# Optimization experiments

Hardware: AMD Instinct MI355X
Metric: run time of the kernel (lower is better)

Reference implementation:

```python
import jax, jax.numpy as jnp
from jax import lax
import numpy as np


D_MODEL = 1024
BATCH = 2
SEQ = 16384
DEPTH = 4
DEC_BATCH = 16
DEC_SEQ = 2048

MLA_HEADS = D_MODEL // 128
QK_NOPE_DIM = 64
QK_ROPE_DIM = 32
V_HEAD_DIM = 64
Q_LORA_RANK = D_MODEL // 4
KV_LORA_RANK = D_MODEL // 8
ROPE_THETA = 10000.0
Q_BLOCK = 128
MLA_OUT = MLA_HEADS * V_HEAD_DIM
POOL_GROUPS = 4
POOL_GROUP_DIM = D_MODEL // 16
POOL_WINDOWS = (2, 4, 8, 16)
POOL_WIDTH = POOL_GROUPS * POOL_GROUP_DIM
MLSTM_HEADS = 4
MLSTM_HEAD_DIM = D_MODEL // 16
MLSTM_WIDTH = MLSTM_HEADS * MLSTM_HEAD_DIM
MLSTM_CHUNK = 128
N_GATES = 4 * MLSTM_HEADS
NEG_BIG = -1e30
MIX_WIDTH = MLA_OUT + POOL_WIDTH + MLSTM_WIDTH
IN_WIDTHS = (Q_LORA_RANK, KV_LORA_RANK, QK_ROPE_DIM, POOL_WIDTH,
             MLSTM_WIDTH, MLSTM_WIDTH, MLSTM_WIDTH, MLSTM_WIDTH, N_GATES)
IN_WIDTH = sum(IN_WIDTHS)
IN_SPLITS = tuple(int(v) for v in np.cumsum(IN_WIDTHS)[:-1])
D_FF = -(-8 * D_MODEL // (3 * 256)) * 256
DEEPNORM_ALPHA = (2 * DEPTH) ** 0.25
DEEPNORM_BETA = (8 * DEPTH) ** -0.25
LN_EPS = 1e-5


def layer_norm(x, g, b):
    xf = x.astype(jnp.float32)
    mu = xf.mean(-1, keepdims=True)
    var = jnp.square(xf - mu).mean(-1, keepdims=True)
    return ((xf - mu) * lax.rsqrt(var + LN_EPS) * g + b).astype(x.dtype)


def rms_norm(x, g):
    xf = x.astype(jnp.float32)
    return (xf * lax.rsqrt(jnp.square(xf).mean(-1, keepdims=True) + LN_EPS) * g).astype(x.dtype)


def rope_tables(seq_len):
    inv = 1.0 / (ROPE_THETA ** (jnp.arange(0, QK_ROPE_DIM, 2, dtype=jnp.float32) / QK_ROPE_DIM))
    ang = jnp.arange(seq_len, dtype=jnp.float32)[:, None] * inv[None, :]
    return jnp.cos(ang), jnp.sin(ang)


def apply_rope(x, cos, sin):
    xf = x.astype(jnp.float32)
    half = QK_ROPE_DIM // 2
    x1, x2 = xf[..., :half], xf[..., half:]
    return jnp.concatenate([x1 * cos - x2 * sin, x2 * cos + x1 * sin], axis=-1).astype(x.dtype)


def mla_mix(c_q, c_kv, k_rope, q_norm_g, w_uq, kv_norm_g, w_ukv):
    B, S, _ = c_q.shape
    q = jnp.einsum('bsr,rn->bsn', rms_norm(c_q, q_norm_g), w_uq).reshape(
        B, S, MLA_HEADS, QK_NOPE_DIM + QK_ROPE_DIM)
    kv = jnp.einsum('bsr,rn->bsn', rms_norm(c_kv, kv_norm_g), w_ukv).reshape(
        B, S, MLA_HEADS, QK_NOPE_DIM + V_HEAD_DIM)
    k_nope, v = kv[..., :QK_NOPE_DIM], kv[..., QK_NOPE_DIM:]
    cos, sin = rope_tables(S)
    q_rope = apply_rope(q[..., QK_NOPE_DIM:], cos[:, None, :], sin[:, None, :])
    k_rope = apply_rope(k_rope, cos, sin)
    q = jnp.concatenate([q[..., :QK_NOPE_DIM], q_rope], axis=-1)
    k = jnp.concatenate(
        [k_nope, jnp.broadcast_to(k_rope[:, :, None, :], (B, S, MLA_HEADS, QK_ROPE_DIM))], axis=-1)
    scale = (QK_NOPE_DIM + QK_ROPE_DIM) ** -0.5
    q_blocks = q.reshape(B, S // Q_BLOCK, Q_BLOCK, MLA_HEADS, -1).transpose(1, 0, 2, 3, 4)

    def attend(q_blk):
        s = jnp.einsum('bqhd,bkhd->bhqk', q_blk, k, preferred_element_type=jnp.float32) * scale
        p = jax.nn.softmax(s, axis=-1).astype(v.dtype)
        return jnp.einsum('bhqk,bkhd->bqhd', p, v)

    o = lax.map(attend, q_blocks)
    return o.transpose(1, 0, 2, 3, 4).reshape(B, S, MLA_OUT)


def pool_mix(xp, w_pool, pool_scale):
    B, S, _ = xp.shape
    xf = xp.astype(jnp.float32)
    cs = jnp.concatenate([jnp.zeros((B, 1, POOL_WIDTH), jnp.float32), jnp.cumsum(xf, axis=1)], axis=1)
    t = jnp.arange(S)
    outs = []
    for g, w in enumerate(POOL_WINDOWS):
        lo = jnp.clip(t - w // 2, 0, S)
        hi = jnp.clip(t + w // 2, 0, S)
        sl = slice(g * POOL_GROUP_DIM, (g + 1) * POOL_GROUP_DIM)
        csg = cs[:, :, sl]
        win_sum = jnp.take(csg, hi, axis=1) - jnp.take(csg, lo, axis=1)
        cnt = (hi - lo).astype(jnp.float32)[None, :, None]
        outs.append(win_sum / cnt - xf[:, :, sl])
    y = jnp.stack(outs, axis=2).astype(xp.dtype)
    y = jnp.einsum('bsgc,gcd->bsgd', y, w_pool).reshape(B, S, POOL_WIDTH)
    return y * pool_scale


def mlstm_chunk_scan(q, k, v, i_pre, f_pre):
    B, H, S, D = q.shape
    L = MLSTM_CHUNK
    NC = S // L

    def to_chunks(a):
        return jnp.moveaxis(a.reshape(B, H, NC, L, *a.shape[3:]), 2, 0)

    logf = jax.nn.log_sigmoid(f_pre)
    lower = jnp.tril(jnp.ones((L, L), dtype=bool))

    def step(carry, inp):
        C, n, m = carry
        qc, kc, vc, ic, fc = inp
        b = jnp.cumsum(fc, axis=-1)
        d_mat = jnp.where(lower, b[..., :, None] - b[..., None, :] + ic[..., None, :], NEG_BIG)
        m_inter = b + m[..., None]
        m_j = jnp.maximum(m_inter, d_mat.max(-1))
        w_intra = jnp.exp(d_mat - m_j[..., None])
        w_inter = jnp.exp(m_inter - m_j)
        scores = jnp.einsum('bhjd,bhsd->bhjs', qc, kc) * w_intra
        num = (w_inter[..., None] * jnp.einsum('bhjk,bhkv->bhjv', qc, C)
               + jnp.einsum('bhjs,bhsv->bhjv', scores, vc))
        den = w_inter * jnp.einsum('bhjk,bhk->bhj', qc, n) + scores.sum(-1)
        h = num / jnp.maximum(jnp.abs(den), jnp.exp(-m_j))[..., None]
        b_last = b[..., -1]
        g = b_last[..., None] - b + ic
        m_new = jnp.maximum(b_last + m, g.max(-1))
        decay = jnp.exp(b_last + m - m_new)
        w_s = jnp.exp(g - m_new[..., None])
        C_new = decay[..., None, None] * C + jnp.einsum('bhs,bhsk,bhsv->bhkv', w_s, kc, vc)
        n_new = decay[..., None] * n + jnp.einsum('bhs,bhsk->bhk', w_s, kc)
        return (C_new, n_new, m_new), h

    init = (jnp.zeros((B, H, D, D), jnp.float32), jnp.zeros((B, H, D), jnp.float32),
            jnp.zeros((B, H), jnp.float32))
    _, h = lax.scan(step, init, (to_chunks(q), to_chunks(k), to_chunks(v),
                                 to_chunks(i_pre), to_chunks(logf)))
    return jnp.moveaxis(h, 0, 2).reshape(B, H, S, D)


def mlstm_mix(q, k, v, o_pre, gates, gate_bias, norm_g):
    B, S, _ = q.shape

    def heads(a):
        return a.astype(jnp.float32).reshape(B, S, MLSTM_HEADS, MLSTM_HEAD_DIM).transpose(0, 2, 1, 3)

    qh, kh, vh = heads(q), heads(k) * MLSTM_HEAD_DIM ** -0.5, heads(v)
    g = (gates.astype(jnp.float32) + gate_bias.astype(jnp.float32)).reshape(
        B, S, 4, MLSTM_HEADS).transpose(2, 0, 3, 1)
    h_fwd = mlstm_chunk_scan(qh, kh, vh, g[0], g[1])
    flip = lambda a: jnp.flip(a, axis=2)
    h_bwd = flip(mlstm_chunk_scan(flip(qh), flip(kh), flip(vh), flip(g[2]), flip(g[3])))
    h = h_fwd + h_bwd
    mu = h.mean(-1, keepdims=True)
    var = jnp.square(h - mu).mean(-1, keepdims=True)
    h = ((h - mu) * lax.rsqrt(var + LN_EPS)).transpose(0, 2, 1, 3).reshape(B, S, MLSTM_WIDTH) * norm_g
    return (jax.nn.sigmoid(o_pre.astype(jnp.float32)) * h).astype(q.dtype)


def encoder_layer(x, w_in, q_norm_g, w_uq, kv_norm_g, w_ukv, w_pool, pool_scale,
                  mlstm_gate_bias, mlstm_norm_g, w_out, ln1_g, ln1_b,
                  w_gate, w_up, w_down, ln2_g, ln2_b):
    proj = jnp.einsum('bsd,dn->bsn', x, w_in)
    c_q, c_kv, k_rope, x_pool, q_m, k_m, v_m, o_m, gates = jnp.split(proj, IN_SPLITS, axis=-1)
    y_mla = mla_mix(c_q, c_kv, k_rope, q_norm_g, w_uq, kv_norm_g, w_ukv)
    y_pool = pool_mix(x_pool, w_pool, pool_scale).astype(x.dtype)
    y_mlstm = mlstm_mix(q_m, k_m, v_m, o_m, gates, mlstm_gate_bias, mlstm_norm_g)
    mix = jnp.einsum('bsm,md->bsd', jnp.concatenate([y_mla, y_pool, y_mlstm], axis=-1), w_out)
    x = layer_norm(DEEPNORM_ALPHA * x + mix, ln1_g, ln1_b)
    hid = jax.nn.silu(jnp.einsum('bsd,df->bsf', x, w_gate)) * jnp.einsum('bsd,df->bsf', x, w_up)
    ffn = jnp.einsum('bsf,fd->bsd', hid, w_down)
    return layer_norm(DEEPNORM_ALPHA * x + ffn, ln2_g, ln2_b)


def setup_inputs(seed: int = 0) -> dict:
    key = jax.random.key(seed)
    ks = jax.random.split(key, 24)

    def nrm(k, shape, scale):
        return jax.random.normal(k, shape, jnp.float32) * scale

    x_prompt = nrm(ks[0], (BATCH, SEQ, D_MODEL), 1.0)
    x_sample = nrm(ks[1], (DEC_BATCH, DEC_SEQ, D_MODEL), 1.0)
    ln_in_g = 1.0 + nrm(ks[2], (D_MODEL,), 0.02)
    ln_in_b = nrm(ks[3], (D_MODEL,), 0.02)
    w_in = nrm(ks[4], (DEPTH, D_MODEL, IN_WIDTH), D_MODEL ** -0.5)
    q_norm_g = 1.0 + nrm(ks[5], (DEPTH, Q_LORA_RANK), 0.02)
    w_uq = nrm(ks[6], (DEPTH, Q_LORA_RANK, MLA_HEADS * (QK_NOPE_DIM + QK_ROPE_DIM)), Q_LORA_RANK ** -0.5)
    kv_norm_g = 1.0 + nrm(ks[7], (DEPTH, KV_LORA_RANK), 0.02)
    w_ukv = nrm(ks[8], (DEPTH, KV_LORA_RANK, MLA_HEADS * (QK_NOPE_DIM + V_HEAD_DIM)), KV_LORA_RANK ** -0.5)
    w_pool = nrm(ks[9], (DEPTH, POOL_GROUPS, POOL_GROUP_DIM, POOL_GROUP_DIM), POOL_GROUP_DIM ** -0.5)
    pool_scale = 1.0 + nrm(ks[10], (DEPTH, POOL_WIDTH), 0.02)
    i_bias = nrm(ks[11], (DEPTH, 2, MLSTM_HEADS), 0.1)
    f_bias = jnp.linspace(3.0, 6.0, MLSTM_HEADS, dtype=jnp.float32)[None, None, :] + nrm(
        ks[12], (DEPTH, 2, MLSTM_HEADS), 0.1)
# ... rest of the reference not shown
```

## Files before the change

kernel.hip:

```cpp
#include <hip/hip_runtime.h>
#include <hip/hip_cooperative_groups.h>
#include <stdint.h>
#include <stdio.h>
namespace cg = cooperative_groups;

#ifndef REP_P1
#define REP_P1 1
#endif
#ifndef REP_P3
#define REP_P3 1
#endif
#ifndef REP_LN
#define REP_LN 1
#endif
#ifndef ONE_LAUNCH
#define ONE_LAUNCH 1
#endif

typedef unsigned short bf16_t;
typedef short bf16x8 __attribute__((ext_vector_type(8)));
typedef float f32x16 __attribute__((ext_vector_type(16)));
typedef float f32x4 __attribute__((ext_vector_type(4)));
typedef float f32x2 __attribute__((ext_vector_type(2)));
typedef unsigned u32x4 __attribute__((ext_vector_type(4)));
// ... 171 lines not shown
  const int tid = otid(), lane = tid & 63, wid = tid >> 6, wm = wid >> 2, wn = wid & 3, r32 = lane & 31, hi = lane >> 5;
  LAS3 unsigned char* lds = (LAS3 unsigned char*)smem;
  const int rowl = wid * 8 + (lane >> 3), gch = (lane & 7) ^ ((rowl >> 1) & 7);
  const bf16_t* pa = A + (size_t)(m0 + rowl) * lda + gch * 8;
  const bf16_t* pb = Bt + (size_t)(n0 + rowl) * K + gch * 8;
  const size_t sa = (size_t)64 * lda, sb = (size_t)64 * K;
  const unsigned wbase = (unsigned)__builtin_amdgcn_readfirstlane(wid * 1024);
#define G_DMA(buf, k0) do { _Pragma("unroll") for (int j_ = 0; j_ < 4; ++j_) { \
    __builtin_amdgcn_global_load_lds((const unsigned*)(pa + j_ * sa + (k0)), (LAS3 unsigned*)(lds + (buf) * 32768 + j_ * 8192 + wbase), 16, 0, 0); \
    __builtin_amdgcn_global_load_lds((const unsigned*)(pb + j_ * sb + (k0)), (LAS3 unsigned*)(lds + 65536 + (buf) * 32768 + j_ * 8192 + wbase), 16, 0, 0); } } while (0)
  f32x16 acc[2][4];
#pragma unroll
  for (int a = 0; a < 2; ++a)
#pragma unroll
    for (int b = 0; b < 4; ++b) acc[a][b] = f32x16{};
  G_DMA(0, 0);
  asm volatile("s_waitcnt vmcnt(0)" ::: "memory");
  __syncthreads();
  const int nk = K >> 6;
  const int swz = (r32 >> 1) & 7;
  int koff[4];
#pragma unroll
  for (int kk = 0; kk < 4; ++kk) koff[kk] = ((kk * 2 + hi) ^ swz) * 16;
  const int aoff = (wm * 128 + r32) * 128, boff = 65536 + (wn * 64 + r32) * 128;
  for (int t = 0; t < nk; ++t) {
    const int buf = t & 1;
    if (t + 1 < nk) G_DMA(buf ^ 1, (t + 1) * 64);
    const LAS3 unsigned char* as = lds + buf * 32768 + aoff; const LAS3 unsigned char* bs = lds + buf * 32768 + boff;
    bf16x8 af[2][4], bfr[2][2];
#define G_LDF(S, KK) do { _Pragma("unroll") for (int mt = 0; mt < 4; ++mt) af[S][mt] = *(const LAS3 bf16x8*)(as + mt * 4096 + koff[KK]); \
      _Pragma("unroll") for (int nt = 0; nt < 2; ++nt) bfr[S][nt] = *(const LAS3 bf16x8*)(bs + nt * 4096 + koff[KK]); } while (0)
    G_LDF(0, 0);
#pragma unroll
    for (int kk = 0; kk < 4; ++kk) {
      if (kk < 3) G_LDF((kk + 1) & 1, kk + 1);
      __builtin_amdgcn_sched_barrier(0);
#pragma unroll
      for (int nt = 0; nt < 2; ++nt)
#pragma unroll
        for (int mt = 0; mt < 4; ++mt) acc[nt][mt] = MFMA32(bfr[kk & 1][nt], af[kk & 1][mt], acc[nt][mt]);
      __builtin_amdgcn_sched_barrier(0);
    }
#undef G_LDF
    asm volatile("s_waitcnt vmcnt(0)" ::: "memory");
    __syncthreads();
  }
#undef G_DMA
  epi(acc, m0, n0, wm, wn, r32, hi);
}

struct EpiInProj {
  bf16_t* proj; float* gates; char* smem;
  __device__ __forceinline__ void operator()(const f32x16 (&acc)[2][4], int m0, int n0, int wm, int wn, int r32, int hi) const {
    const int lane = r32 + 32 * hi, wid = wm * 4 + wn;
    bf16_t* wl = (bf16_t*)smem + wid * (32 * 72);
    const int c = lane & 7, rq = lane >> 3;
#pragma unroll
    for (int mt = 0; mt < 4; ++mt) {
      const int m = m0 + wm * 128 + mt * 32 + r32;
#pragma unroll
      for (int nt = 0; nt < 2; ++nt)
#pragma unroll
        for (int g = 0; g < 4; ++g) {
          const int nb = n0 + wn * 64 + nt * 32 + g * 8 + hi * 4;
          const f32x16& a = acc[nt][mt];
          u32x2 w = {pk2(a[4 * g], a[4 * g + 1]), pk2(a[4 * g + 2], a[4 * g + 3])};
          *(u32x2*)(wl + r32 * 72 + nt * 32 + g * 8 + hi * 4) = w;
          if (nb >= C_G && nb < INW) { f32x4 v = {a[4 * g], a[4 * g + 1], a[4 * g + 2], a[4 * g + 3]}; *(f32x4*)(gates + (size_t)m * 16 + (nb - C_G)) = v; }
        }
      asm volatile("s_waitcnt lgkmcnt(0)" ::: "memory");
#pragma unroll
      for (int i = 0; i < 4; ++i) {
        const int rr = rq + 8 * i;
        const u32x4 v = *(const u32x4*)(wl + rr * 72 + c * 8);
        *(u32x4*)(proj + (size_t)(m0 + wm * 128 + mt * 32 + rr) * NPROJ + n0 + wn * 64 + c * 8) = v;
      }
      asm volatile("s_waitcnt lgkmcnt(0)" ::: "memory");
    }
    __syncthreads();
  }
};

struct EpiQUp {
  bf16_t* Q; const float* rs; const f32x2* rope; int smask;
  __device__ __forceinline__ void operator()(const f32x16 (&acc)[2][4], int m0, int n0, int wm, int wn, int r32, int hi) const {
#pragma unroll
    for (int mt = 0; mt < 4; ++mt) {
      const int ml = wm * 128 + mt * 32 + r32, m = m0 + ml; const float r = rs[ml]; const int pos = m & smask;
#pragma unroll
      for (int nt = 0; nt < 2; ++nt) {
        const int nb0 = n0 + wn * 64 + nt * 32; const int t32 = nb0 >> 5; const bool isrope = (t32 % 3) == 2;
        float v[16];
#pragma unroll
        for (int k = 0; k < 16; ++k) v[k] = acc[nt][mt][k] * r;
        if (isrope) {
#pragma unroll
          for (int g = 0; g < 2; ++g)
#pragma unroll
            for (int i = 0; i < 4; ++i) {
              const int dd = 8 * g + 4 * hi + i; const f32x2 cs = rope[pos * 16 + dd];
              const float x1 = v[4 * g + i], x2 = v[4 * g + i + 8];
              v[4 * g + i] = x1 * cs[0] - x2 * cs[1]; v[4 * g + i + 8] = x2 * cs[0] + x1 * cs[1];
            }
        }
#pragma unroll
        for (int g = 0; g < 4; ++g) { u32x2 w = {pk2(v[4 * g], v[4 * g + 1]), pk2(v[4 * g + 2], v[4 * g + 3])}; *(u32x2*)(Q + (size_t)m * 768 + nb0 + g * 8 + hi * 4) = w; }
      }
    }
  }
};

struct EpiKVUp {
  bf16_t* Kn; bf16_t* Vt; const float* rs; int S, slog, smask;
  __device__ __forceinline__ void operator()(const f32x16 (&acc)[2][4], int m0, int n0, int wm, int wn, int r32, int hi) const {
#pragma unroll
    for (int mt = 0; mt < 4; ++mt) {
      const int ml = wm * 128 + mt * 32 + r32, m = m0 + ml; const float r = rs[ml]; const int pos = m & smask, b = m >> slog;
#pragma unroll
      for (int nt = 0; nt < 2; ++nt) {
        const int nb0 = n0 + wn * 64 + nt * 32; const int head = nb0 >> 7, d0 = nb0 & 127;
        if (d0 < 64) {
#pragma unroll
          for (int g = 0; g < 4; ++g) { const f32x16& a = acc[nt][mt];
            u32x2 w = {pk2(a[4 * g] * r, a[4 * g + 1] * r), pk2(a[4 * g + 2] * r, a[4 * g + 3] * r)};
            *(u32x2*)(Kn + (size_t)m * 512 + head * 64 + d0 + g * 8 + hi * 4) = w; }
        } else {
#pragma unroll
          for (int k = 0; k < 16; ++k) { const int dv = d0 - 64 + 8 * (k >> 2) + 4 * hi + (k & 3);
            Vt[((size_t)(b * 8 + head) * 64 + dv) * S + pos] = f2bf(acc[nt][mt][k] * r); }
        }
      }
    }
  }
};

struct EpiResid {
  float* x; char* smem;
  __device__ __forceinline__ void operator()(const f32x16 (&acc)[2][4], int m0, int n0, int wm, int wn, int r32, int hi) const {
    const int lane = r32 + 32 * hi, wid = wm * 4 + wn;
    float* wl = (float*)smem + wid * (32 * 68);
    const int c = lane & 15, rq = lane >> 4;
    float* xb = x + (size_t)(m0 + wm * 128 + rq) * 1024 + n0 + wn * 64 + c * 4;
    f32x4 xc[8], xn[8];
#pragma unroll
    for (int i = 0; i < 8; ++i) xc[i] = *(const f32x4*)(xb + (size_t)(4 * i) * 1024);
#pragma unroll
    for (int mt = 0; mt < 4; ++mt) {
      if (mt < 3) {
#pragma unroll
        for (int i = 0; i < 8; ++i) xn[i] = *(const f32x4*)(xb + (size_t)((mt + 1) * 32 + 4 * i) * 1024);
      }
#pragma unroll
      for (int nt = 0; nt < 2; ++nt)
#pragma unroll
        for (int g = 0; g < 4; ++g) { const f32x16& a = acc[nt][mt];
          f32x4 v = {a[4 * g], a[4 * g + 1], a[4 * g + 2], a[4 * g + 3]};
          *(f32x4*)(wl + r32 * 68 + nt * 32 + g * 8 + hi * 4) = v; }
      asm volatile("s_waitcnt lgkmcnt(0)" ::: "memory");
      f32x4 ov[8];
#pragma unroll
      for (int i = 0; i < 8; ++i) { const f32x4 a = *(const f32x4*)(wl + (rq + 4 * i) * 68 + c * 4); ov[i] = xc[i] * DN_ALPHA + a; }
#pragma unroll
      for (int i = 0; i < 8; ++i) *(f32x4*)(xb + (size_t)(mt * 32 + 4 * i) * 1024) = ov[i];
      asm volatile("s_waitcnt lgkmcnt(0)" ::: "memory");
#pragma unroll
      for (int i = 0; i < 8; ++i) xc[i] = xn[i];
    }
    __syncthreads();
  }
};

struct EpiGU {
  bf16_t* hid; char* smem;
  __device__ __forceinline__ void operator()(const f32x16 (&acc)[2][4], int m0, int n0, int wm, int wn, int r32, int hi) const {
    const int hb = (n0 + wn * 64) >> 1;
    const int lane = r32 + 32 * hi, wid = wm * 4 + wn;
    bf16_t* wl = (bf16_t*)smem + wid * (32 * 40);
    const int c = lane & 3, rq = lane >> 2;
#pragma unroll
    for (int mt = 0; mt < 4; ++mt) {
#pragma unroll
      for (int g = 0; g < 4; ++g) {
        float o[4];
#pragma unroll
        for (int i = 0; i < 4; ++i) { const float gt = acc[0][mt][4 * g + i], up = acc[1][mt][4 * g + i]; o[i] = gt * up * __builtin_amdgcn_rcpf(1.f + __builtin_amdgcn_exp2f(-1.4426950408889634f * gt)); }
        u32x2 w = {pk2(o[0], o[1]), pk2(o[2], o[3])};
        *(u32x2*)(wl + r32 * 40 + g * 8 + hi * 4) = w;
      }
      asm volatile("s_waitcnt lgkmcnt(0)" ::: "memory");
#pragma unroll
      for (int i = 0; i < 2; ++i) {
        const int rr = rq + 16 * i;
        const u32x4 v = *(const u32x4*)(wl + rr * 40 + c * 8);
        *(u32x4*)(hid + (size_t)(m0 + wm * 128 + mt * 32 + rr) * DFF + hb + c * 8) = v;
      }
      asm volatile("s_waitcnt lgkmcnt(0)" ::: "memory");
    }
    __syncthreads();
  }
};

namespace pg8 {
#define PG8_LAS __attribute__((address_space(3)))
typedef unsigned short bf16_t;
typedef short bf16x8 __attribute__((ext_vector_type(8)));
typedef float f32x4 __attribute__((ext_vector_type(4)));
typedef unsigned u32x4 __attribute__((ext_vector_type(4)));
constexpr int BM = 256, BK = 64, HALF = 128, HTB = HALF * BK * 2  , STAGE_BYTES = 8 * HTB, NXCD = 8, WGM = 8;

__host__ __device__ __forceinline__ int lds_byte(int r, int c) { const int st = (r >> 4) * 2 + (c >> 5), rr = r & 15, cc = c & 31, ob = rr * 64 + cc * 2; return st * 1024 + (ob ^ (((ob >> 9) & 1) << 5)); }
__host__ __device__ __forceinline__ void stage_rc(int b, int& R, int& C) { const int st = b / 1024, sb = b % 1024, swz = sb ^ (((sb >> 9) & 1) << 5); R = (st >> 1) * 16 + swz / 64; C = (st & 1) * 32 + (swz % 64) / 2; }
__host__ __device__ __forceinline__ int perm32(int rho) { const int n = rho >> 4, i = rho & 15; return 8 * (i >> 2) + 4 * n + (i & 3); }

struct Unit { int pm, pn; };
// ... 232 lines not shown
#ifndef A_SKEW
#define A_SKEW 1
#endif
    if (A_SKEW > 0 && wid >= 4) __builtin_amdgcn_s_sleep(A_SKEW);
    f32x16 p0, p1;
    bf16x8 vf[8];
    { const bf16_t* kb = Ks + buf * A_KBUF + r32 * A_KS + hi * 8;
      bf16x8 kf[12];
#pragma unroll
      for (int d0 = 0; d0 < 6; ++d0) { kf[2 * d0] = *(const bf16x8*)(kb + d0 * 16); kf[2 * d0 + 1] = *(const bf16x8*)(kb + 32 * A_KS + d0 * 16); }
      __builtin_amdgcn_sched_barrier(0);
      p0 = MFMA32(kf[0], qr[0], negm); p1 = MFMA32(kf[1], qr[0], negm);
#pragma unroll
      for (int d0 = 1; d0 < 6; ++d0) { p0 = MFMA32(kf[2 * d0], qr[d0], p0); p1 = MFMA32(kf[2 * d0 + 1], qr[d0], p1); }
      __builtin_amdgcn_sched_barrier(0);
      const bf16_t* vb = Vs + buf * A_VBUF + r32 * A_VS + hi * 8;
#pragma unroll
      for (int d0 = 0; d0 < 2; ++d0)
#pragma unroll
        for (int ks = 0; ks < 4; ++ks) vf[d0 * 4 + ks] = *(const bf16x8*)(vb + d0 * 32 * A_VS + ks * 16);
      __builtin_amdgcn_sched_barrier(0);
    }
#define MX3(a, b, c) __builtin_fmaxf(__builtin_fmaxf((a), (b)), (c))
    float pmax;
    { float a = MX3(p0[0], p0[1], p0[2]), b2 = MX3(p0[3], p0[4], p0[5]);
      a = MX3(a, p0[6], p0[7]); b2 = MX3(b2, p0[8], p0[9]); a = MX3(a, p0[10], p0[11]); b2 = MX3(b2, p0[12], p0[13]); a = MX3(a, p0[14], p0[15]);
      b2 = MX3(b2, p1[0], p1[1]); a = MX3(a, p1[2], p1[3]); b2 = MX3(b2, p1[4], p1[5]); a = MX3(a, p1[6], p1[7]); b2 = MX3(b2, p1[8], p1[9]);
      a = MX3(a, p1[10], p1[11]); b2 = MX3(b2, p1[12], p1[13]); a = MX3(a, p1[14], p1[15]); pmax = __builtin_fmaxf(a, b2); }
#undef MX3
    { auto rr = __builtin_amdgcn_permlane32_swap(__float_as_uint(pmax), __float_as_uint(pmax), false, false);
      pmax = fmaxf(__uint_as_float(rr[0]), __uint_as_float(rr[1])); }
    if (j == 0 || __any(pmax > A_THR)) {
      const float delta = (j == 0) ? pmax : fmaxf(pmax, 0.f);
#pragma unroll
      for (int r = 0; r < 16; ++r) { p0[r] -= delta; p1[r] -= delta; }
      m_ref += delta;
#pragma unroll
      for (int r = 0; r < 16; ++r) negm[r] = -m_ref;
      if (j > 0) {
        const float al = __builtin_amdgcn_exp2f(-delta); l_reg *= al;
        if (hi == 0) wsf[r32] = al;
        asm volatile("s_waitcnt lgkmcnt(0)" ::: "memory");
#pragma unroll
        for (int r = 0; r < 16; ++r) { const float f = wsf[crow(r, hi)]; o[0][r] *= f; o[1][r] *= f; }
        asm volatile("s_waitcnt lgkmcnt(0)" ::: "memory");
      }
    }
    float ps = 0.f, ps2 = 0.f;
#pragma unroll
    for (int r = 0; r < 16; ++r) { p0[r] = __builtin_amdgcn_exp2f(p0[r]); ps += p0[r]; }
#pragma unroll
    for (int r = 0; r < 16; ++r) { p1[r] = __builtin_amdgcn_exp2f(p1[r]); ps2 += p1[r]; }
    ps += ps2;
    { auto rr = __builtin_amdgcn_permlane32_swap(__float_as_uint(ps), __float_as_uint(ps), false, false);
      ps = __uint_as_float(rr[0]) + __uint_as_float(rr[1]); }
    l_reg += ps;
    bf16x8 pa0, pa1, pa2, pa3;
    PK4(p0, 0, pa0); PK4(p0, 8, pa1); PK4(p1, 0, pa2); PK4(p1, 8, pa3);
    __builtin_amdgcn_sched_barrier(0);
    o[0] = MFMA32(pa0, vf[0], o[0]); o[1] = MFMA32(pa0, vf[4], o[1]);
    o[0] = MFMA32(pa1, vf[1], o[0]); o[1] = MFMA32(pa1, vf[5], o[1]);
    o[0] = MFMA32(pa2, vf[2], o[0]); o[1] = MFMA32(pa2, vf[6], o[1]);
    o[0] = MFMA32(pa3, vf[3], o[0]); o[1] = MFMA32(pa3, vf[7], o[1]);
    __builtin_amdgcn_sched_barrier(0);
    if (j + 1 < NT) A_STORE(buf ^ 1);
    __syncthreads();
  }
#undef A_LOAD
#undef A_STORE
  if (hi == 0) wsf[32 + r32] = l_reg;
  asm volatile("s_waitcnt lgkmcnt(0)" ::: "memory");
  bf16_t* yp = Y + (rowbase + q0) * 1024 + h * 64 + r32;
#pragma unroll
  for (int r = 0; r < 16; ++r) {
    const int orow = crow(r, hi); const float rl = __builtin_amdgcn_rcpf(wsf[32 + orow]);
    yp[(size_t)orow * 1024] = f2bf(o[0][r] * rl); yp[(size_t)orow * 1024 + 32] = f2bf(o[1][r] * rl);
  }
  __syncthreads();
}

__device__ void phase_pool_rope(const bf16_t* __restrict__ proj, bf16_t* __restrict__ Y, bf16_t* __restrict__ KR, const f32x2* __restrict__ rope, int S) {
  const int smask = S - 1;
  const int gtid = blockIdx.x * NTHR + otid(), gstr = gridDim.x * NTHR;
  for (int idx = gtid; idx < MT * 32; idx += gstr) {
    const int m = idx >> 5, c = idx & 31, g = c >> 3, w = 2 << g, pos = m & smask;
    int lo = pos - (w >> 1); if (lo < 0) lo = 0; int hi = pos + (w >> 1); if (hi > S) hi = S;
    const bf16_t* base = proj + (size_t)(m - pos) * NPROJ + C_POOL + c * 8;
    float s[8];
#pragma unroll
    for (int k = 0; k < 8; ++k) s[k] = 0.f;
    for (int t = lo; t < hi; ++t) { const u32x4 v = *(const u32x4*)(base + (size_t)t * NPROJ);
#pragma unroll
      for (int k = 0; k < 4; ++k) { s[2 * k] += bflo(v[k]); s[2 * k + 1] += bfhi(v[k]); } }
    const float rc = 1.f / (float)(hi - lo);
    const u32x4 xv = *(const u32x4*)(base + (size_t)pos * NPROJ);
    u32x4 o;
#pragma unroll
    for (int k = 0; k < 4; ++k) o[k] = pk2(s[2 * k] * rc - bflo(xv[k]), s[2 * k + 1] * rc - bfhi(xv[k]));
    *(u32x4*)(Y + (size_t)m * 1024 + 512 + c * 8) = o;
  }
  for (int idx = gtid; idx < MT * 16; idx += gstr) {
    const int m = idx >> 4, i = idx & 15, pos = m & smask;
    const float x1 = bf2f(proj[(size_t)m * NPROJ + C_KR + i]), x2 = bf2f(proj[(size_t)m * NPROJ + C_KR + 16 + i]);
    const f32x2 cs = rope[pos * 16 + i];
    KR[(size_t)m * 32 + i] = f2bf(x1 * cs[0] - x2 * cs[1]); KR[(size_t)m * 32 + 16 + i] = f2bf(x2 * cs[0] + x1 * cs[1]);
  }
}

__device__ __forceinline__ float logsigmoidf(float f) { return fminf(f, 0.f) - log1pf(__expf(-fabsf(f))); }
constexpr int ML_T = 136;
constexpr int ML_R = 72;

__device__ void mlstm_pass1(int cgi, int hh, const bf16_t* __restrict__ proj, const float* __restrict__ gates, const float* __restrict__ gbias,
                            float* __restrict__ stU, float* __restrict__ stN, float* __restrict__ stS, char* smem) {
  const int tid = otid(), lane = tid & 63, wid = tid >> 6, r32 = lane & 31, hi = lane >> 5;
  bf16_t* Vt = (bf16_t*)smem; bf16_t* Kw = Vt + 64 * ML_T;
  float* sc = (float*)(Kw + 2 * 64 * ML_T); float* lfs = sc; float* als = sc + 256; float* wss = sc + 512; float* red = sc + 768;
  const int item = cgi * 4 + hh; const size_t m0 = (size_t)cgi * 128;
  float ipre = 0.f;
  if (tid < 256) { const int dir = tid >> 7, s = tid & 127; const float* gp = gates + (m0 + s) * 16;
    ipre = gp[(2 * dir) * 4 + hh] + gbias[(2 * dir) * 4 + hh];
    const float f = gp[(2 * dir + 1) * 4 + hh] + gbias[(2 * dir + 1) * 4 + hh];
    lfs[tid] = logsigmoidf(f); }
  __syncthreads();
  if (tid < 256) { const int dir = tid >> 7, s = tid & 127; float b = 0.f;
#pragma unroll
    for (int t4 = 0; t4 < 32; ++t4) { const f32x4 v = *(const f32x4*)(lfs + dir * 128 + 4 * t4);
#pragma unroll
      for (int k = 0; k < 4; ++k) { const int t = 4 * t4 + k; const bool in = dir ? (t >= s) : (t <= s); b += in ? v[k] : 0.f; } }
    als[tid] = ipre - b;
    if (dir == 0 && s == 127) red[0] = b;
    if (dir == 1 && s == 0) red[1] = b; }
  __syncthreads();
  if (tid < 256) { const int dir = tid >> 7, s = tid & 127; float mx = als[dir * 128];
#pragma unroll
    for (int t4 = 0; t4 < 32; ++t4) { const f32x4 v = *(const f32x4*)(als + dir * 128 + 4 * t4); mx = fmaxf(fmaxf(mx, fmaxf(v[0], v[1])), fmaxf(v[2], v[3])); }
    wss[tid] = __expf(als[tid] - mx);
    if (s == 0) { stS[(size_t)(item * 2 + dir) * 4 + 0] = red[dir]; stS[(size_t)(item * 2 + dir) * 4 + 1] = mx; } }
  __syncthreads();
#pragma unroll
  for (int it = 0; it < 2; ++it) { const int idx = tid + NTHR * it, s = idx & 127, c = idx >> 7;
    const bf16_t* rp = proj + (m0 + s) * NPROJ + hh * 64 + c * 8;
    const u32x4 kc = *(const u32x4*)(rp + C_KM), vc = *(const u32x4*)(rp + C_VM);
    const float w0 = wss[s] * 0.125f, w1 = wss[128 + s] * 0.125f;
#pragma unroll
    for (int k = 0; k < 4; ++k) {
      const float ka = bflo(kc[k]), kb = bfhi(kc[k]);
      Kw[(8 * c + 2 * k) * ML_T + s] = f2bf(ka * w0); Kw[(8 * c + 2 * k + 1) * ML_T + s] = f2bf(kb * w0);
      Kw[64 * ML_T + (8 * c + 2 * k) * ML_T + s] = f2bf(ka * w1); Kw[64 * ML_T + (8 * c + 2 * k + 1) * ML_T + s] = f2bf(kb * w1);
      Vt[(8 * c + 2 * k) * ML_T + s] = (bf16_t)(vc[k] & 0xffffu); Vt[(8 * c + 2 * k + 1) * ML_T + s] = (bf16_t)(vc[k] >> 16);
    } }
  __syncthreads();
  { const int dir = wid >> 2, kb = (wid >> 1) & 1, vb = wid & 1;
    f32x16 acc = f32x16{};
    const bf16_t* ap = Kw + dir * 64 * ML_T + (kb * 32 + r32) * ML_T + hi * 8; const bf16_t* bp = Vt + (vb * 32 + r32) * ML_T + hi * 8;
#pragma unroll
    for (int ks = 0; ks < 8; ++ks) acc = MFMA32(*(const bf16x8*)(ap + ks * 16), *(const bf16x8*)(bp + ks * 16), acc);
    float* up = stU + (size_t)(item * 2 + dir) * 4096 + vb * 32 + r32;
#pragma unroll
    for (int r = 0; r < 16; ++r) up[(kb * 32 + crow(r, hi)) * 64] = acc[r]; }
  if (tid < 128) { const int dir = tid >> 6, kd = tid & 63; const bf16_t* kp = Kw + dir * 64 * ML_T + kd * ML_T; float s = 0.f;
    for (int t = 0; t < 128; ++t) s += bf2f(kp[t]);
    stN[(size_t)(item * 2 + dir) * 64 + kd] = s; }
  __syncthreads();
}

template <int EPT, int GS>
__device__ void mlstm_pass2(int ch, int part, int NC, float* __restrict__ stU, float* __restrict__ stN, float* __restrict__ stS) {
  const int tid = otid(); const int b = ch >> 3, hh = (ch >> 1) & 3, dir = ch & 1;
  const int e0 = part * (NTHR * EPT) + tid;
  const bool own_n = (part == 0) && (tid < 64);
  float sv[EPT], nv = 0.f, m = 0.f;
#pragma unroll
  for (int i = 0; i < EPT; ++i) sv[i] = 0.f;
  for (int st0 = 0; st0 < NC; st0 += GS) {
    float uu[GS][EPT], un[GS], bs[GS], ml[GS];
#pragma unroll
    for (int q = 0; q < GS; ++q) {
      const int step = st0 + q, c = dir ? (NC - 1 - step) : step;
      const size_t base = (size_t)(((b * NC + c) * 4 + hh) * 2 + dir);
      bs[q] = stS[base * 4 + 0]; ml[q] = stS[base * 4 + 1];
#pragma unroll
      for (int i = 0; i < EPT; ++i) uu[q][i] = stU[base * 4096 + e0 + NTHR * i];
      un[q] = own_n ? stN[base * 64 + tid] : 0.f;
    }
#pragma unroll
    for (int q = 0; q < GS; ++q) {
      const int step = st0 + q, c = dir ? (NC - 1 - step) : step;
// ... 167 lines not shown

__device__ __forceinline__ XcdBarrier xcd_barrier_post(unsigned* bar, volatile LAS unsigned* st) {
    XcdBarrier b; b.bar = bar; b.x = xb_xcc_id(); b.st = st;
    if (threadIdx.x == 0) (void)xb_add(&bar[XB_XCNT(b.x)], 1u);
    return b;
}
__device__ __forceinline__ void xcd_barrier_complete(unsigned* bar, unsigned x, unsigned& nloc, unsigned& nx) {
    const unsigned G = gridDim.x * gridDim.y * gridDim.z;
    unsigned sum, cnt, mine, sp = 0u;
    for (;;) {
        sum = 0u; cnt = 0u; mine = 0u;
#pragma unroll
        for (unsigned j = 0; j < 16; ++j) { const unsigned c = xb_ld(&bar[XB_XCNT(j)]); sum += c; cnt += (c > 0u) ? 1u : 0u; mine = (j == x) ? c : mine; }
        if (sum == G) break;
        __builtin_amdgcn_s_sleep(1);
        if ((++sp & 255u) == 0u) { if (xb_ld(&bar[XB_TMO])) break; if (sp > XB_SPIN_CAP) { atomicAdd(&bar[XB_TMO], 1u); break; } }
    }
    nloc = mine > 0u ? mine : 1u; nx = cnt > 0u ? cnt : 1u;
}

__device__ __forceinline__ void xcd_barrier(const XcdBarrier& b) {
    asm volatile("s_waitcnt vmcnt(0)" ::: "memory");
    __syncthreads();
    if (threadIdx.x == 0) {
        unsigned* bar = b.bar;
        __builtin_amdgcn_s_waitcnt(0);
        unsigned nloc = b.st[0], nx = b.st[1];
        if (nloc == 0u) { xcd_barrier_complete(bar, b.x, nloc, nx); b.st[0] = nloc; b.st[1] = nx; }
        const unsigned old = xb_add(&bar[XB_XSUB(b.x)], 1u);
        const unsigned gen = old / nloc;
        if (old + 1u == (gen + 1u) * nloc) {
            __builtin_amdgcn_fence(__ATOMIC_RELEASE, "agent");
            asm volatile("s_waitcnt vmcnt(0)" ::: "memory");
            const unsigned og = xb_add(&bar[XB_TOP], 1u);
            const unsigned tg = og / nx;
            if (og + 1u == (tg + 1u) * nx) xb_add(&bar[XB_TOPGEN], 1u);
            else XB_SPIN(xb_ld(&bar[XB_TOPGEN]) == tg, bar);
            __builtin_amdgcn_fence(__ATOMIC_ACQUIRE, "agent");
            xb_add(&bar[XB_XGEN(b.x)], 1u);
            asm volatile("s_waitcnt vmcnt(0)" ::: "memory");
        } else {
            XB_SPIN(xb_ld(&bar[XB_XGEN(b.x)]) == gen, bar);
            __builtin_amdgcn_fence(__ATOMIC_ACQUIRE, "agent");
            asm volatile("s_waitcnt vmcnt(0)" ::: "memory");
        }
    }
    __syncthreads();
}

constexpr int PH_PER_TRUNK = 1 + 8 * DEPTH, N_PHASES = 1 + 2 * PH_PER_TRUNK;

__device__ void run_phase(const Params& p, int ph, char* smem) {
  if (ph == 0) { if (blockIdx.x == 0) { const int t0 = otid();
      ((unsigned*)(p.ws + OFF_CNT))[t0] = 0u; ((unsigned*)(p.ws + OFF_CNT))[t0 + NTHR] = 0u;
      float* idv = (float*)(p.ws + OFF_ID); idv[t0] = 1.f; idv[t0 + NTHR] = 1.f; idv[1024 + t0] = 0.f; idv[1024 + t0 + NTHR] = 0.f; }
    phase_prep(p, smem); return; }
  const int tr = (ph - 1) / PH_PER_TRUNK, q = (ph - 1) % PH_PER_TRUNK;
  const int S = tr ? 2048 : 16384, slog = tr ? 11 : 14, nseq = tr ? 16 : 2;
  float* x32 = p.out + (size_t)tr * MT * 1024;
  unsigned char* ws = p.ws;
  bf16_t* XB = (bf16_t*)(ws + OFF_XB); bf16_t* Y = (bf16_t*)(ws + OFF_Y); bf16_t* PROJ = (bf16_t*)(ws + OFF_PROJ);
  bf16_t* Qb = (bf16_t*)(ws + OFF_Q); bf16_t* KN = (bf16_t*)(ws + OFF_KN); bf16_t* VT = (bf16_t*)(ws + OFF_VT); bf16_t* KR = (bf16_t*)(ws + OFF_KR);
  float* GATES = (float*)(ws + OFF_GATES); float* STU = (float*)(ws + OFF_STU); float* STN = (float*)(ws + OFF_STN); float* STS = (float*)(ws + OFF_STS);
  bf16_t* HID = (bf16_t*)(ws + OFF_HID); const f32x2* ROPE = (const f32x2*)(ws + OFF_ROPE);
  f32x2* STAT = (f32x2*)(ws + OFF_STAT); const float* IDV = (const float*)(ws + OFF_ID);
  if (q == 0) { phase_ln(p.in[tr], x32, XB, p.in[2], p.in[3], MT, STAT, true); return; }
  const int l = (q - 1) / 8, sub = (q - 1) % 8;
  const unsigned char* wl = ws + OFF_W + (size_t)l * W_LAYER;
  const int G = gridDim.x, B = blockIdx.x;
#ifdef ONLY_SUB
  switch (ONLY_SUB) {
#else
  switch (sub) {
#endif
    case 0: {
      pg8::Gemm g{XB, (const bf16_t*)(wl + W_IN), MT, NPROJ, 1024, 1024}; pg8::StaticOrder So; So.init(MT, NPROJ, G, B);
      pg8::EpiInProj2 E{PROJ, GATES};
      pg8::gemm_phase<pg8::EpiInProj2, pg8::StaticOrder, true, true>((PG8_LAS unsigned char*)smem, g, So, E);
    } break;
    case 1: {
      float* rs = (float*)(smem + G_SMEM_BYTES);
      for (int rep1 = 0; rep1 < REP_P1; ++rep1) {
      for (int i = 0, pm, pn; tile_order(i, G, B, 128, 3, pm, pn); ++i) {
        row_rms(PROJ + C_CQ, NPROJ, 256, pm * 256, rs); EpiQUp E{Qb, rs, ROPE, S - 1};
        gemm_tile(PROJ + C_CQ, NPROJ, (const bf16_t*)(wl + W_UQ), 256, pm * 256, pn * 256, smem, E);
        __syncthreads();
      }
      for (int i = 0, pm, pn; tile_order(i, G, B, 128, 4, pm, pn); ++i) {
        row_rms(PROJ + C_CKV, NPROJ, 128, pm * 256, rs); EpiKVUp E{KN, VT, rs, S, slog, S - 1};
        gemm_tile(PROJ + C_CKV, NPROJ, (const bf16_t*)(wl + W_UKV), 128, pm * 256, pn * 256, smem, E);
        __syncthreads();
      }
      phase_pool_rope(PROJ, Y, KR, ROPE, S);
      for (int t = B; t < 256 * 4; t += G) mlstm_pass1(t >> 2, t & 3, PROJ, GATES, p.in[11] + l * 16, STU, STN, STS, smem);
      }
    } break;
    case 2: {
      unsigned* cnt = (unsigned*)(ws + OFF_CNT) + (tr * DEPTH + l) * 64;
      if (B < 128) {
        if (tr == 0) mlstm_pass2<1, 32>(B >> 3, B & 7, S >> 7, STU, STN, STS); else mlstm_pass2<8, 4>(B, 0, S >> 7, STU, STN, STS);
        __builtin_amdgcn_fence(__ATOMIC_RELEASE, "agent");
        asm volatile("s_waitcnt vmcnt(0)" ::: "memory");
        __syncthreads();
        if (threadIdx.x == 0) __hip_atomic_fetch_add(cnt, 1u, __ATOMIC_RELEASE, __HIP_MEMORY_SCOPE_AGENT);
      }
      const int nqb = S >> 8;
      for (int t = B; t < 1024; t += G) { const int qb = t % nqb, bh = t / nqb; attn_unit(Qb, KN, VT, KR, Y, S, bh >> 3, bh & 7, qb, smem); }
      if (threadIdx.x == 0) { while (__hip_atomic_load(cnt, __ATOMIC_ACQUIRE, __HIP_MEMORY_SCOPE_AGENT) < 128u) __builtin_amdgcn_s_sleep(2); }
      __syncthreads();
      __builtin_amdgcn_fence(__ATOMIC_ACQUIRE, "agent");
      asm volatile("s_waitcnt vmcnt(0)" ::: "memory");
      for (int t = B; t < 256 * 4; t += G) mlstm_pass3(t >> 2, t & 3, PROJ, GATES, p.in[11] + l * 16, p.in[12] + l * 256, STU, STN, STS, Y, smem);
    } break;
    case 3: {
      pg8::Gemm g{Y, (const bf16_t*)(wl + W_OUT), MT, 1024, 1024, 1024}; pg8::StaticOrder So; So.init(MT, 1024, G, B);
      pg8::EpiResid2 E{x32, STAT, l ? p.in[19] + (l - 1) * 1024 : IDV, l ? p.in[20] + (l - 1) * 1024 : IDV + 1024};
      pg8::gemm_phase<pg8::EpiResid2, pg8::StaticOrder, true, true>((PG8_LAS unsigned char*)smem, g, So, E);
    } break;
    case 4: phase_ln(x32, nullptr, XB, p.in[14] + l * 1024, p.in[15] + l * 1024, MT, STAT, false); break;
    case 5: {
      pg8::Gemm g{XB, (const bf16_t*)(wl + W_GU), MT, NGU, 1024, 1024}; pg8::StaticOrder So; So.init(MT, NGU, G, B);
      pg8::EpiGU2 E{HID};
      pg8::gemm_phase<pg8::EpiGU2, pg8::StaticOrder, true, true>((PG8_LAS unsigned char*)smem, g, So, E);
    } break;
    case 6: {
      pg8::Gemm g{HID, (const bf16_t*)(wl + W_DN), MT, 1024, DFF, DFF}; pg8::StaticOrder So; So.init(MT, 1024, G, B);
      pg8::EpiResid2 E{x32, STAT, p.in[14] + l * 1024, p.in[15] + l * 1024};
      pg8::gemm_phase<pg8::EpiResid2, pg8::StaticOrder, true, true>((PG8_LAS unsigned char*)smem, g, So, E);
    } break;
    case 7: phase_ln(x32, (l == DEPTH - 1) ? x32 : nullptr, XB, p.in[19] + l * 1024, p.in[20] + l * 1024, MT, STAT, false); break;
  }
}

__global__ void __launch_bounds__(NTHR) fwd_kernel(Params p) {
  extern __shared__ __attribute__((aligned(16))) char smem[];
  cg::grid_group grid = cg::this_grid();
  volatile LAS unsigned* st = (volatile LAS unsigned*)((LAS unsigned char*)smem + (LDS_BYTES - 16));
  if (threadIdx.x < 2) st[threadIdx.x] = 0u;
  __syncthreads();
  XcdBarrier xb = xcd_barrier_post((unsigned*)(p.ws + OFF_XBAR), st);
  for (int ph = p.ph_lo; ph < p.ph_hi; ++ph) {
    run_phase(p, ph, smem);
    if (ph + 1 < p.ph_hi) {
      if (ph == p.ph_lo) grid.sync();
      else xcd_barrier(xb);
    }
  }
}

extern "C" void kernel_launch(void* const* d_in, const int* in_sizes, int n_in, void* d_out, int out_size, void* d_ws, size_t ws_size, hipStream_t stream) {
  static int grid_blocks = 0;
  if (!grid_blocks) {
    int dev = 0, cus = 0, per_cu = 0;
    hipGetDevice(&dev);
    hipDeviceGetAttribute(&cus, hipDeviceAttributeMultiprocessorCount, dev);
    hipFuncSetAttribute((const void*)fwd_kernel, hipFuncAttributeMaxDynamicSharedMemorySize, LDS_BYTES);
    hipOccupancyMaxActiveBlocksPerMultiprocessor(&per_cu, (const void*)fwd_kernel, NTHR, LDS_BYTES);
    if (per_cu < 1) per_cu = 1;
    grid_blocks = cus * per_cu;
    if (ws_size < OFF_END) fprintf(stderr, "kernel_launch: workspace too small (%zu < %zu)\n", ws_size, (size_t)OFF_END);
  }
  Params p{};
  for (int i = 0; i < 21; ++i) p.in[i] = (const float*)d_in[i];
  p.out = (float*)d_out; p.ws = (unsigned char*)d_ws;
#if ONE_LAUNCH
  p.ph_lo = 0; p.ph_hi = N_PHASES;
  (void)hipMemsetAsync((char*)d_ws + OFF_XBAR, 0, XCD_BAR_WORDS * 4, stream);
  void* args[] = {&p};
  hipError_t e = hipLaunchCooperativeKernel((const void*)fwd_kernel, dim3(grid_blocks), dim3(NTHR), args, LDS_BYTES, stream);
  if (e != hipSuccess) fprintf(stderr, "cooperative launch failed: %s (grid %d)\n", hipGetErrorString(e), grid_blocks);
#else
  for (int ph = 0; ph < N_PHASES; ++ph) { p.ph_lo = ph; p.ph_hi = ph + 1; hipLaunchKernelGGL(fwd_kernel, dim3(grid_blocks), dim3(NTHR), LDS_BYTES, stream, p); }
#endif
}
```

Baseline: 16.31 ms.

## Stage Q/K/V epilogue stores through LDS, slide pooling window, vectorize rope, remap attention units

The Q and K up-projection epilogues now write through a per-warp LDS tile so global stores are full 16-byte row-contiguous writes. The V transpose scatter is replaced by an LDS transpose followed by vectorized stores. Pooling uses a sliding-window running sum over 8 consecutive positions instead of recomputing each window, KR rope is vectorized, and attention work items are remapped across blocks when the grid has 256 blocks. The aim is to cut uncoalesced global writes and redundant pooling loads, at the cost of extra LDS traffic and waits, plus a bf16-sum order change in pooling.

```diff
diff --git a/kernel.hip b/kernel.hip
--- a/kernel.hip
+++ b/kernel.hip
@@ -277,8 +277,11 @@
 };
 
 struct EpiQUp {
-  bf16_t* Q; const float* rs; const f32x2* rope; int smask;
+  bf16_t* Q; const float* rs; const f32x2* rope; int smask; char* smem;
   __device__ __forceinline__ void operator()(const f32x16 (&acc)[2][4], int m0, int n0, int wm, int wn, int r32, int hi) const {
+    const int lane = r32 + 32 * hi, wid = wm * 4 + wn;
+    bf16_t* wl = (bf16_t*)smem + wid * 2560;
+    const int c = lane & 7, rq = lane >> 3;
 #pragma unroll
     for (int mt = 0; mt < 4; ++mt) {
       const int ml = wm * 128 + mt * 32 + r32, m = m0 + ml; const float r = rs[ml]; const int pos = m & smask;
@@ -299,32 +302,51 @@
             }
         }
 #pragma unroll
-        for (int g = 0; g < 4; ++g) { u32x2 w = {pk2(v[4 * g], v[4 * g + 1]), pk2(v[4 * g + 2], v[4 * g + 3])}; *(u32x2*)(Q + (size_t)m * 768 + nb0 + g * 8 + hi * 4) = w; }
-      }
+        for (int g = 0; g < 4; ++g) { u32x2 w = {pk2(v[4 * g], v[4 * g + 1]), pk2(v[4 * g + 2], v[4 * g + 3])}; *(u32x2*)(wl + r32 * 72 + nt * 32 + g * 8 + hi * 4) = w; }
+      }
+      asm volatile("s_waitcnt lgkmcnt(0)" ::: "memory");
+#pragma unroll
+      for (int i = 0; i < 4; ++i) { const int rr = rq + 8 * i; const u32x4 w = *(const u32x4*)(wl + rr * 72 + c * 8);
+        *(u32x4*)(Q + (size_t)(m0 + wm * 128 + mt * 32 + rr) * 768 + n0 + wn * 64 + c * 8) = w; }
+      asm volatile("s_waitcnt lgkmcnt(0)" ::: "memory");
     }
   }
 };
 
 struct EpiKVUp {
-  bf16_t* Kn; bf16_t* Vt; const float* rs; int S, slog, smask;
+  bf16_t* Kn; bf16_t* Vt; const float* rs; int S, slog, smask; char* smem;
   __device__ __forceinline__ void operator()(const f32x16 (&acc)[2][4], int m0, int n0, int wm, int wn, int r32, int hi) const {
+    const int lane = r32 + 32 * hi, wid = wm * 4 + wn;
+    bf16_t* wl = (bf16_t*)smem + wid * 2560;
+    const int nbw = n0 + wn * 64, head = nbw >> 7; const bool isv = (nbw & 64) != 0;
 #pragma unroll
     for (int mt = 0; mt < 4; ++mt) {
-      const int ml = wm * 128 + mt * 32 + r32, m = m0 + ml; const float r = rs[ml]; const int pos = m & smask, b = m >> slog;
-#pragma unroll
-      for (int nt = 0; nt < 2; ++nt) {
-        const int nb0 = n0 + wn * 64 + nt * 32; const int head = nb0 >> 7, d0 = nb0 & 127;
-        if (d0 < 64) {
+      const int ml = wm * 128 + mt * 32 + r32; const float r = rs[ml];
+      const int mg = m0 + wm * 128 + mt * 32;
+      if (!isv) {
+#pragma unroll
+        for (int nt = 0; nt < 2; ++nt)
 #pragma unroll
           for (int g = 0; g < 4; ++g) { const f32x16& a = acc[nt][mt];
             u32x2 w = {pk2(a[4 * g] * r, a[4 * g + 1] * r), pk2(a[4 * g + 2] * r, a[4 * g + 3] * r)};
-            *(u32x2*)(Kn + (size_t)m * 512 + head * 64 + d0 + g * 8 + hi * 4) = w; }
-        } else {
-#pragma unroll
-          for (int k = 0; k < 16; ++k) { const int dv = d0 - 64 + 8 * (k >> 2) + 4 * hi + (k & 3);
-            Vt[((size_t)(b * 8 + head) * 64 + dv) * S + pos] = f2bf(acc[nt][mt][k] * r); }
-        }
-      }
+            *(u32x2*)(wl + r32 * 72 + nt * 32 + g * 8 + hi * 4) = w; }
+        asm volatile("s_waitcnt lgkmcnt(0)" ::: "memory");
+        const int c = lane & 7, rq = lane >> 3;
+#pragma unroll
+        for (int i = 0; i < 4; ++i) { const int rr = rq + 8 * i; const u32x4 w = *(const u32x4*)(wl + rr * 72 + c * 8);
+          *(u32x4*)(Kn + (size_t)(mg + rr) * 512 + head * 64 + c * 8) = w; }
+      } else {
+#pragma unroll
+        for (int nt = 0; nt < 2; ++nt)
+#pragma unroll
+          for (int k = 0; k < 16; ++k) { const int dv = nt * 32 + 8 * (k >> 2) + 4 * hi + (k & 3); wl[dv * 40 + r32] = f2bf(acc[nt][mt][k] * r); }
+        asm volatile("s_waitcnt lgkmcnt(0)" ::: "memory");
+        const int cc = lane & 3, dq = lane >> 2; const int pos0 = mg & smask, bb = mg >> slog;
+#pragma unroll
+        for (int i = 0; i < 4; ++i) { const int dvr = dq + 16 * i; const u32x4 w = *(const u32x4*)(wl + dvr * 40 + cc * 8);
+          *(u32x4*)(Vt + ((size_t)(bb * 8 + head) * 64 + dvr) * S + pos0 + cc * 8) = w; }
+      }
+      asm volatile("s_waitcnt lgkmcnt(0)" ::: "memory");
     }
   }
 };
@@ -723,28 +745,48 @@
 __device__ void phase_pool_rope(const bf16_t* __restrict__ proj, bf16_t* __restrict__ Y, bf16_t* __restrict__ KR, const f32x2* __restrict__ rope, int S) {
   const int smask = S - 1;
   const int gtid = blockIdx.x * NTHR + otid(), gstr = gridDim.x * NTHR;
-  for (int idx = gtid; idx < MT * 32; idx += gstr) {
-    const int m = idx >> 5, c = idx & 31, g = c >> 3, w = 2 << g, pos = m & smask;
-    int lo = pos - (w >> 1); if (lo < 0) lo = 0; int hi = pos + (w >> 1); if (hi > S) hi = S;
-    const bf16_t* base = proj + (size_t)(m - pos) * NPROJ + C_POOL + c * 8;
-    float s[8];
-#pragma unroll
-    for (int k = 0; k < 8; ++k) s[k] = 0.f;
-    for (int t = lo; t < hi; ++t) { const u32x4 v = *(const u32x4*)(base + (size_t)t * NPROJ);
-#pragma unroll
-      for (int k = 0; k < 4; ++k) { s[2 * k] += bflo(v[k]); s[2 * k + 1] += bfhi(v[k]); } }
-    const float rc = 1.f / (float)(hi - lo);
-    const u32x4 xv = *(const u32x4*)(base + (size_t)pos * NPROJ);
-    u32x4 o;
-#pragma unroll
-    for (int k = 0; k < 4; ++k) o[k] = pk2(s[2 * k] * rc - bflo(xv[k]), s[2 * k + 1] * rc - bfhi(xv[k]));
-    *(u32x4*)(Y + (size_t)m * 1024 + 512 + c * 8) = o;
-  }
-  for (int idx = gtid; idx < MT * 16; idx += gstr) {
-    const int m = idx >> 4, i = idx & 15, pos = m & smask;
-    const float x1 = bf2f(proj[(size_t)m * NPROJ + C_KR + i]), x2 = bf2f(proj[(size_t)m * NPROJ + C_KR + 16 + i]);
-    const f32x2 cs = rope[pos * 16 + i];
-    KR[(size_t)m * 32 + i] = f2bf(x1 * cs[0] - x2 * cs[1]); KR[(size_t)m * 32 + 16 + i] = f2bf(x2 * cs[0] + x1 * cs[1]);
+  for (int idx = gtid; idx < (MT / 8) * 32; idx += gstr) {
+    const int tb = idx >> 5, c = idx & 31, g = c >> 3, half = 1 << g, t0 = tb * 8, pos0 = t0 & smask;
+    const bf16_t* base = proj + (size_t)(t0 - pos0) * NPROJ + C_POOL + c * 8;
+    float sum[8];
+#pragma unroll
+    for (int k = 0; k < 8; ++k) sum[k] = 0.f;
+    { int lo = pos0 - half; if (lo < 0) lo = 0; int hi = pos0 + half; if (hi > S) hi = S;
+      for (int t = lo; t < hi; ++t) { const u32x4 v = *(const u32x4*)(base + (size_t)t * NPROJ);
+#pragma unroll
+        for (int k = 0; k < 4; ++k) { sum[2 * k] += bflo(v[k]); sum[2 * k + 1] += bfhi(v[k]); } } }
+#pragma unroll
+    for (int q = 0; q < 8; ++q) {
+      const int pos = pos0 + q; int lo = pos - half; if (lo < 0) lo = 0; int hi = pos + half; if (hi > S) hi = S;
+      const float rc = 1.f / (float)(hi - lo);
+      const u32x4 xv = *(const u32x4*)(base + (size_t)pos * NPROJ);
+      u32x4 o;
+#pragma unroll
+      for (int k = 0; k < 4; ++k) o[k] = pk2(sum[2 * k] * rc - bflo(xv[k]), sum[2 * k + 1] * rc - bfhi(xv[k]));
+      *(u32x4*)(Y + (size_t)(t0 + q) * 1024 + 512 + c * 8) = o;
+      if (q < 7) {
+        if (pos + half < S) { const u32x4 v = *(const u32x4*)(base + (size_t)(pos + half) * NPROJ);
+#pragma unroll
+          for (int k = 0; k < 4; ++k) { sum[2 * k] += bflo(v[k]); sum[2 * k + 1] += bfhi(v[k]); } }
+        if (pos - half >= 0) { const u32x4 v = *(const u32x4*)(base + (size_t)(pos - half) * NPROJ);
+#pragma unroll
+          for (int k = 0; k < 4; ++k) { sum[2 * k] -= bflo(v[k]); sum[2 * k + 1] -= bfhi(v[k]); } }
+      }
+    }
+  }
+  for (int idx = gtid; idx < MT * 2; idx += gstr) {
+    const int m = idx >> 1, hf = idx & 1, pos = m & smask;
+    const bf16_t* pp = proj + (size_t)m * NPROJ + C_KR + hf * 8;
+    const u32x4 a = *(const u32x4*)pp, b2 = *(const u32x4*)(pp + 16);
+    u32x4 o1, o2;
+#pragma unroll
+    for (int k = 0; k < 4; ++k) {
+      const f32x2 c0 = rope[pos * 16 + hf * 8 + 2 * k], c1 = rope[pos * 16 + hf * 8 + 2 * k + 1];
+      const float x1a = bflo(a[k]), x1b = bfhi(a[k]), x2a = bflo(b2[k]), x2b = bfhi(b2[k]);
+      o1[k] = pk2(x1a * c0[0] - x2a * c0[1], x1b * c1[0] - x2b * c1[1]);
+      o2[k] = pk2(x2a * c0[0] + x1a * c0[1], x2b * c1[0] + x1b * c1[1]);
+    }
+    *(u32x4*)(KR + (size_t)m * 32 + hf * 8) = o1; *(u32x4*)(KR + (size_t)m * 32 + 16 + hf * 8) = o2;
   }
 }
 
@@ -1078,12 +1120,12 @@
       float* rs = (float*)(smem + G_SMEM_BYTES);
       for (int rep1 = 0; rep1 < REP_P1; ++rep1) {
       for (int i = 0, pm, pn; tile_order(i, G, B, 128, 3, pm, pn); ++i) {
-        row_rms(PROJ + C_CQ, NPROJ, 256, pm * 256, rs); EpiQUp E{Qb, rs, ROPE, S - 1};
+        row_rms(PROJ + C_CQ, NPROJ, 256, pm * 256, rs); EpiQUp E{Qb, rs, ROPE, S - 1, smem};
         gemm_tile(PROJ + C_CQ, NPROJ, (const bf16_t*)(wl + W_UQ), 256, pm * 256, pn * 256, smem, E);
         __syncthreads();
       }
       for (int i = 0, pm, pn; tile_order(i, G, B, 128, 4, pm, pn); ++i) {
-        row_rms(PROJ + C_CKV, NPROJ, 128, pm * 256, rs); EpiKVUp E{KN, VT, rs, S, slog, S - 1};
+        row_rms(PROJ + C_CKV, NPROJ, 128, pm * 256, rs); EpiKVUp E{KN, VT, rs, S, slog, S - 1, smem};
         gemm_tile(PROJ + C_CKV, NPROJ, (const bf16_t*)(wl + W_UKV), 128, pm * 256, pn * 256, smem, E);
         __syncthreads();
       }
@@ -1101,7 +1143,7 @@
         if (threadIdx.x == 0) __hip_atomic_fetch_add(cnt, 1u, __ATOMIC_RELEASE, __HIP_MEMORY_SCOPE_AGENT);
       }
       const int nqb = S >> 8;
-      for (int t = B; t < 1024; t += G) { const int qb = t % nqb, bh = t / nqb; attn_unit(Qb, KN, VT, KR, Y, S, bh >> 3, bh & 7, qb, smem); }
+      for (int t0 = B; t0 < 1024; t0 += G) { const int t = (G == 256) ? (t0 & ~255) + (B & 7) * 32 + (B >> 3) : t0; const int qb = t % nqb, bh = t / nqb; attn_unit(Qb, KN, VT, KR, Y, S, bh >> 3, bh & 7, qb, smem); }
       if (threadIdx.x == 0) { while (__hip_atomic_load(cnt, __ATOMIC_ACQUIRE, __HIP_MEMORY_SCOPE_AGENT) < 128u) __builtin_amdgcn_s_sleep(2); }
       __syncthreads();
       __builtin_amdgcn_fence(__ATOMIC_ACQUIRE, "agent");
```

New measurement: 15.92 ms. 2.4% less time.
